# Kernel optimization log

Hardware: AMD Instinct MI355X
Metric: run time of the kernel (lower is better)

Reference implementation:

```python
"""Hybrid parallel-branch decoder trunk (2 layers, post-LN with DeepNorm scaling).

Each layer: one combined input projection of the residual stream x (B,S,D) whose
columns are partitioned among four causal token mixers, their Mamba-style SiLU
gate paths and four per-channel merge gates.
  A: multi-scale causal pooling mixer (4 channel groups, trailing windows 2/4/8/16)
  B: chunked spatial gating unit (gMLP, 8 head groups, 128x128 lower-triangular W_s)
  C: sliding-window grouped-query attention (window 128) with per-head sinks and a
     T5 relative-position bias table shared by all layers, in banded 128-blocks
  D: Conformer convolution module (GLU -> causal depthwise conv 31 -> LayerNorm ->
     swish)
Each branch output is multiplied by SiLU(gate path), projected to D_MODEL, scaled by
sigmoid merge gates and summed; one output projection follows, then
x <- LayerNorm(alpha * x + out).
Input x: (BATCH, SEQ, D_MODEL) float32. Output: (BATCH, SEQ, D_MODEL).
"""
import math
import jax, jax.numpy as jnp
from jax import lax
import numpy as np

D_MODEL = 2048
BATCH = 1
SEQ = 16384
DEPTH = 2

N_BRANCH = 4
BRANCH_W = 1024

POOL_W = BRANCH_W
POOL_WINDOWS = (2, 4, 8, 16)
POOL_GROUPS = len(POOL_WINDOWS)
POOL_GW = POOL_W // POOL_GROUPS

SGU_W = BRANCH_W
SGU_HEADS = 8
SGU_HD = SGU_W // SGU_HEADS
CHUNK = 128

N_Q_HEADS = 16
N_KV_HEADS = 2
Q_PER_KV = N_Q_HEADS // N_KV_HEADS
HEAD_DIM = 64
ATTN_W = N_Q_HEADS * HEAD_DIM
KV_W = N_KV_HEADS * HEAD_DIM
WINDOW = 128
BLOCK = 128
NUM_BUCKETS = 32
MAX_DISTANCE = 128

CONV_W = BRANCH_W
CONV_K = 31

ALPHA = (2 * DEPTH) ** 0.25
BETA = (8 * DEPTH) ** -0.25
LN_EPS = 1e-5

IN_SPLITS = (POOL_W, POOL_W,
             SGU_W, SGU_W, SGU_W,
             ATTN_W, KV_W, KV_W, ATTN_W,
             2 * CONV_W, CONV_W,
             N_BRANCH * D_MODEL)
D_IN = sum(IN_SPLITS)
SPLIT_POINTS = [int(p) for p in np.cumsum(IN_SPLITS)[:-1]]


def layer_norm(x, g, b):
    xf = x.astype(jnp.float32)
    mu = jnp.mean(xf, axis=-1, keepdims=True)
    var = jnp.mean(jnp.square(xf - mu), axis=-1, keepdims=True)
    y = (xf - mu) * lax.rsqrt(var + LN_EPS) * g.astype(jnp.float32) + b.astype(jnp.float32)
    return y.astype(x.dtype)


def t5_bucket(n):
    """Unidirectional T5 bucket of non-negative distance n (int32)."""
    max_exact = NUM_BUCKETS // 2
    nf = jnp.maximum(n, 1).astype(jnp.float32)
    large = max_exact + (jnp.log(nf / max_exact) / math.log(MAX_DISTANCE / max_exact)
                         * (NUM_BUCKETS - max_exact)).astype(jnp.int32)
    large = jnp.minimum(large, NUM_BUCKETS - 1)
    return jnp.where(n < max_exact, n, large)


def band_geometry():
    """Distance q-k inside a band [previous block | current block]: (BLOCK, 2*BLOCK)."""
    i = jnp.arange(BLOCK)[:, None]
    j = jnp.arange(2 * BLOCK)[None, :]
    return i + BLOCK - j


def relative_band_bias(rel_bias):
    """rel_bias (NUM_BUCKETS, N_Q_HEADS) -> (N_KV_HEADS, Q_PER_KV, BLOCK, 2*BLOCK)."""
    d = jnp.clip(band_geometry(), 0, WINDOW - 1)
    bias = rel_bias[t5_bucket(d)]
    bias = jnp.transpose(bias, (2, 0, 1)).astype(jnp.float32)
    return bias.reshape(N_KV_HEADS, Q_PER_KV, BLOCK, 2 * BLOCK)


def pool_mixer(xa, w_grp, scale):
    """xa (B,S,POOL_W): causal trailing-window mean minus token, per-group linear, scale."""
    b, s, _ = xa.shape
    xg = xa.reshape(b, s, POOL_GROUPS, POOL_GW)
    cs = jnp.cumsum(xg.astype(jnp.float32), axis=1)
    cs_pad = jnp.concatenate([jnp.zeros_like(cs[:, :1]), cs], axis=1)
    t = jnp.arange(s)[:, None]
    win = jnp.array(POOL_WINDOWS, dtype=jnp.int32)[None, :]
    lo = jnp.maximum(t + 1 - win, 0)
    cnt = jnp.minimum(t + 1, win).astype(jnp.float32)
    gidx = jnp.arange(POOL_GROUPS)[None, :]
    window_sum = cs - cs_pad[:, lo, gidx, :]
    pooled = (window_sum / cnt[None, :, :, None]).astype(xa.dtype)
    mix = pooled - xg
    y = jnp.einsum('bsgc,gcd->bsgd', mix, w_grp).reshape(b, s, POOL_W)
    return y * scale


def spatial_gating(u, v, ln_g, ln_b, w_s, b_s):
    """u, v (B,S,SGU_W); w_s (H,CHUNK,CHUNK) lower-triangular in use; b_s (H,CHUNK)."""
    b, s, _ = v.shape
    nc = s // CHUNK
    vn = layer_norm(v, ln_g, ln_b).reshape(b, nc, CHUNK, SGU_HEADS, SGU_HD)
    causal = jnp.tril(jnp.ones((CHUNK, CHUNK), dtype=bool))
    w = jnp.where(causal[None], w_s, jnp.zeros_like(w_s))
    sp = jnp.einsum('hts,bnshd->bnthd', w, vn) + jnp.transpose(b_s)[None, None, :, :, None]
    return u * sp.reshape(b, s, SGU_W)


def sliding_window_attention(q, k, v, sinks, band_bias):
    """q (B,S,ATTN_W), k/v (B,S,KV_W), sinks (N_Q_HEADS,), band_bias (Hkv,G,BLOCK,2B)."""
    b, s, _ = q.shape
    nb = s // BLOCK
    qb = q.reshape(b, nb, BLOCK, N_KV_HEADS, Q_PER_KV, HEAD_DIM)
    kb = k.reshape(b, nb, BLOCK, N_KV_HEADS, HEAD_DIM)
    vb = v.reshape(b, nb, BLOCK, N_KV_HEADS, HEAD_DIM)

    def band(t):
        prev = jnp.concatenate([jnp.zeros_like(t[:, :1]), t[:, :-1]], axis=1)
        return jnp.concatenate([prev, t], axis=2)

    k_band, v_band = band(kb), band(vb)
    logits = jnp.einsum('bnqhgd,bnkhd->bnhgqk', qb, k_band).astype(jnp.float32)
    logits = logits * (HEAD_DIM ** -0.5) + band_bias[None, None]
    d = band_geometry()
    in_window = (d >= 0) & (d < WINDOW)
    has_prev = (jnp.arange(nb)[:, None] > 0) | (jnp.arange(2 * BLOCK)[None, :] >= BLOCK)
    mask = in_window[None] & has_prev[:, None, :]
    logits = jnp.where(mask[None, :, None, None], logits, jnp.float32(-1e30))
    sink = jnp.broadcast_to(sinks.astype(jnp.float32).reshape(1, 1, N_KV_HEADS, Q_PER_KV, 1, 1),
                            logits.shape[:-1] + (1,))
    probs = jax.nn.softmax(jnp.concatenate([logits, sink], axis=-1), axis=-1)[..., :-1]
    o = jnp.einsum('bnhgqk,bnkhd->bnqhgd', probs.astype(v.dtype), v_band)
    return o.reshape(b, s, ATTN_W)


def conformer_conv(d_in, conv_w, conv_b, ln_g, ln_b):
    """d_in (B,S,2*CONV_W): GLU -> causal depthwise conv -> LayerNorm -> swish."""
    val, gate = jnp.split(d_in, 2, axis=-1)
    glu = val * jax.nn.sigmoid(gate)
    y = lax.conv_general_dilated(glu, conv_w[:, None, :], window_strides=(1,),
                                 padding=[(CONV_K - 1, 0)],
                                 dimension_numbers=('NWC', 'WIO', 'NWC'),
                                 feature_group_count=CONV_W) + conv_b
    return jax.nn.silu(layer_norm(y, ln_g, ln_b))


def setup_inputs(seed: int = 0) -> dict:
    key = jax.random.key(seed)
    ks = jax.random.split(key, 20)
    nrm = lambda k, shape: jax.random.normal(k, shape, dtype=jnp.float32)
    return {
        "x": nrm(ks[0], (BATCH, SEQ, D_MODEL)),
        "w_in": nrm(ks[1], (DEPTH, D_MODEL, D_IN)) * D_MODEL ** -0.5,
        "pool_w": nrm(ks[2], (DEPTH, POOL_GROUPS, POOL_GW, POOL_GW)) * POOL_GW ** -0.5,
        "pool_scale": 1.0 + 0.1 * nrm(ks[3], (DEPTH, POOL_W)),
        "sgu_ln_g": 1.0 + 0.1 * nrm(ks[4], (DEPTH, SGU_W)),
        "sgu_ln_b": 0.1 * nrm(ks[5], (DEPTH, SGU_W)),
        "sgu_w": nrm(ks[6], (DEPTH, SGU_HEADS, CHUNK, CHUNK)) * 0.5 * CHUNK ** -0.5,
        "sgu_b": 1.0 + 0.1 * nrm(ks[7], (DEPTH, SGU_HEADS, CHUNK)),
        "attn_sinks": 0.5 * nrm(ks[8], (DEPTH, N_Q_HEADS)),
        "rel_bias": 0.5 * nrm(ks[9], (NUM_BUCKETS, N_Q_HEADS)),
        "conv_w": nrm(ks[10], (DEPTH, CONV_K, CONV_W)) * CONV_K ** -0.5,
        "conv_b": 0.02 * nrm(ks[11], (DEPTH, CONV_W)),
        "conv_ln_g": 1.0 + 0.1 * nrm(ks[12], (DEPTH, CONV_W)),
        "conv_ln_b": 0.1 * nrm(ks[13], (DEPTH, CONV_W)),
        "w_branch": nrm(ks[14], (DEPTH, N_BRANCH, BRANCH_W, D_MODEL)) * BRANCH_W ** -0.5 * BETA,
        "w_out": nrm(ks[15], (DEPTH, D_MODEL, D_MODEL)) * D_MODEL ** -0.5 * BETA,
        "ln_g": 1.0 + 0.1 * nrm(ks[16], (DEPTH, D_MODEL)),
        "ln_b": 0.1 * nrm(ks[17], (DEPTH, D_MODEL)),
    }


def reference(x, w_in, pool_w, pool_scale, sgu_ln_g, sgu_ln_b, sgu_w, sgu_b, attn_sinks,
              rel_bias, conv_w, conv_b, conv_ln_g, conv_ln_b, w_branch, w_out, ln_g, ln_b):
    b, s, _ = x.shape
    band_bias = relative_band_bias(rel_bias)
    for l in range(DEPTH):
        h = jnp.einsum('bsd,de->bse', x, w_in[l])
        (a_in, a_gate, u, v, b_gate, q, k, vv, c_gate,
         d_in, d_gate, g_logits) = jnp.split(h, SPLIT_POINTS, axis=-1)

        y_a = pool_mixer(a_in, pool_w[l], pool_scale[l]) * jax.nn.silu(a_gate)
        y_b = spatial_gating(u, v, sgu_ln_g[l], sgu_ln_b[l], sgu_w[l], sgu_b[l]) * jax.nn.silu(b_gate)
        y_c = sliding_window_attention(q, k, vv, attn_sinks[l], band_bias) * jax.nn.silu(c_gate)
        y_d = conformer_conv(d_in, conv_w[l], conv_b[l], conv_ln_g[l], conv_ln_b[l]) * jax.nn.silu(d_gate)

        gates = jax.nn.sigmoid(g_logits.reshape(b, s, N_BRANCH, D_MODEL))
        branches = (y_a, y_b, y_c, y_d)
        merged = gates[:, :, 0] * jnp.einsum('bsc,cd->bsd', branches[0], w_branch[l, 0])
        for i in range(1, N_BRANCH):
            merged = merged + gates[:, :, i] * jnp.einsum('bsc,cd->bsd', branches[i], w_branch[l, i])
        out = jnp.einsum('bsd,de->bse', merged, w_out[l])
        x = layer_norm(ALPHA * x + out, ln_g[l], ln_b[l])
    return x
```

## Files before the change

kernel.hip:

```cpp
#include <hip/hip_runtime.h>
#include <hip/hip_cooperative_groups.h>
#include <cstdio>
namespace cg = cooperative_groups;

#define LAS __attribute__((address_space(3)))
typedef unsigned short bf16_t;
typedef short bf16x8 __attribute__((ext_vector_type(8)));
typedef float f32x4 __attribute__((ext_vector_type(4)));
typedef float f32x2 __attribute__((ext_vector_type(2)));
typedef unsigned u32x4 __attribute__((ext_vector_type(4)));
typedef unsigned u32x2 __attribute__((ext_vector_type(2)));

#ifndef N_LAUNCH_MODE
#define N_LAUNCH_MODE 1
#endif

constexpr int SEQ = 16384, DM = 2048, DIN = 18688, NMIX = 10496  , HMW = 8448  , HGW = 8192, DEPTH = 2;
constexpr int C_AIN = 0, C_AGATE = 1024, C_UG = 2048, C_V = 3072, C_Q = 4096, C_K = 5120, C_VV = 5248, C_CGATE = 5376, C_GLU = 6400, C_DGATE = 7424;
constexpr float LN_EPS = 1e-5f;
constexpr float ALPHA = 1.4142135623730951f;

constexpr size_t SZ_WIN = (size_t)DIN * DM * 2;
constexpr size_t WS_WIN = 0;
constexpr size_t WS_WB = WS_WIN + 2 * SZ_WIN;
// ... 52 lines not shown
    int nM, nN, nwg, G, c, limit;
    __device__ void init(int M, int N, int G_, int c_) { nM = M / BM; nN = N / BM; nwg = nM * nN; G = G_; c = c_; limit = nwg; }
    __device__ bool next(int i, Unit& u) const {
        const long L = (long)i * G + c; if (L >= limit) return false;
        int wgid = (int)L; { const int q = nwg / NXCD, r = nwg % NXCD, xcd = wgid % NXCD, off = wgid / NXCD; wgid = (xcd < r ? xcd * (q + 1) : r * (q + 1) + (xcd - r) * q) + off; }
        const int nig = WGM * nN, gid = wgid / nig, fm = gid * WGM, gsz = (nM - fm) < WGM ? (nM - fm) : WGM;
        u.pm = fm + ((wgid % nig) % gsz); u.pn = (wgid % nig) / gsz; return true;
    }
};
struct ExtraOrder {
    int pm, pn;
    __device__ bool next(int i, Unit& u) const { if (i != 0) return false; u.pm = pm; u.pn = pn; return true; }
};
struct PoolOrder {
    int G, c;
    __device__ bool next(int i, Unit& u) const { const int L = i * G + c; if (L >= 256) return false; u.pm = L; u.pn = L >> 6; return true; }
};
struct BrOrder {
    StaticOrder so;
    __device__ bool next(int i, Unit& u) const { Unit t; if (!so.next(i >> 2, t)) return false; const int b = i & 3; u.pm = b * 64 + t.pm; u.pn = b * 8 + t.pn; return true; }
};

template <bool ALIGN_EPI, bool SP2, class Epi, class Sched>
__device__ __forceinline__ void gemm_phase(LAS unsigned char* lds, const Gemm g, const Sched& S, const Epi& E) {
    int tid_ = threadIdx.x; OPAQUE_V(tid_); int K_ = g.K; OPAQUE_S(K_);
    const int tid = tid_, wid = __builtin_amdgcn_readfirstlane(tid >> 6), lane = tid & 63, wr = wid >> 2, wc = wid & 3, fr = lane & 15, fq = lane >> 4;
    const int K = K_, nt = K / BK;
    unsigned voffA[2], voffB[2];
#pragma unroll
    for (int i = 0; i < 2; ++i) { int R, C; stage_rc(tid * 16 + i * 8192, R, C); const int Rb = Epi::PERM ? ((R & ~31) + perm32(R & 31)) : R;
        voffA[i] = (unsigned)(R * K + C) * 2u; voffB[i] = (unsigned)(Rb * K + C) * 2u; }
    const size_t kstep = (size_t)(BK * 2);
    const size_t hstep = (size_t)HALF * K * 2;
    const size_t tstep = 2 * hstep;
    const unsigned ldsw = (unsigned)wid * 1024u;
    const int aoff = lds_byte(wr * 64 + fr, fq * 8), boff = lds_byte(wc * 32 + fr, fq * 8);
#define PG8_SA(b, h) (((b) * 2 + (h)) * HTB)
#define PG8_SB(b, h) ((4 + (b) * 2 + (h)) * HTB)
#define PG8_STAGE(bufoff, gbase, voff) do { _Pragma("unroll") for (int _i = 0; _i < 2; ++_i) \
        __builtin_amdgcn_global_load_lds((const unsigned*)((const char*)(gbase) + (voff)[_i]), (LAS unsigned*)(lds + (bufoff) + ldsw + _i * 8192), 16, 0, 0); } while (0)
#define PG8_LDA(dst, b, h) do { _Pragma("unroll") for (int m = 0; m < 4; ++m) _Pragma("unroll") for (int k = 0; k < 2; ++k) dst[m][k] = *(const LAS bf16x8*)(lds + PG8_SA(b, h) + aoff + m * 2048 + k * 1024); } while (0)
#define PG8_LDB(dst, b, h) do { _Pragma("unroll") for (int n = 0; n < 2; ++n) _Pragma("unroll") for (int k = 0; k < 2; ++k) dst[n][k] = *(const LAS bf16x8*)(lds + PG8_SB(b, h) + boff + n * 2048 + k * 1024); } while (0)
#define PG8_MMA(ai, bj, At, Bt) do { __builtin_amdgcn_s_setprio(1); _Pragma("unroll") for (int m = 0; m < 4; ++m) _Pragma("unroll") for (int n = 0; n < 2; ++n) _Pragma("unroll") for (int k = 0; k < 2; ++k) \
        acc[ai][bj][m][n] = __builtin_amdgcn_mfma_f32_16x16x32_bf16(Bt[n][k], At[m][k], acc[ai][bj][m][n], 0, 0, 0); __builtin_amdgcn_s_setprio(0); } while (0)
#define PG8_WAIT_V(n) asm volatile("s_waitcnt vmcnt(" #n ")" ::: "memory")
#define PG8_WAIT_L(n) asm volatile("s_waitcnt lgkmcnt(" #n ")" ::: "memory")
#define PG8_BAR __builtin_amdgcn_s_barrier()
#define PG8_SCHED __builtin_amdgcn_sched_barrier(0)
    Unit cur, nxt; int ui = 0;
    if (!S.next(0, cur)) return;
    f32x4 acc[2][2][4][2];
#pragma unroll
    for (int a = 0; a < 2; ++a)
#pragma unroll
        for (int b = 0; b < 2; ++b)
#pragma unroll
            for (int m = 0; m < 4; ++m)
#pragma unroll
                for (int n = 0; n < 2; ++n) acc[a][b][m][n] = (f32x4){0.f, 0.f, 0.f, 0.f};
    bf16x8 At[4][2], B0[2][2], B1[2][2];
    const char* cA = (const char*)g.A + (size_t)cur.pm * tstep; const char* cB = (const char*)g.Bt + (size_t)cur.pn * tstep;
    if constexpr (SP2) {
        PG8_STAGE(PG8_SB(0, 0), cB, voffB); PG8_STAGE(PG8_SB(0, 1), cB + hstep, voffB); PG8_STAGE(PG8_SA(0, 0), cA, voffA); PG8_STAGE(PG8_SA(0, 1), cA + hstep, voffA);
        if (wr == 1) PG8_BAR;
        PG8_WAIT_V(2); PG8_BAR;
        PG8_STAGE(PG8_SB(1, 0), cB + kstep, voffB); PG8_STAGE(PG8_SA(1, 0), cA + kstep, voffA); PG8_STAGE(PG8_SB(1, 1), cB + hstep + kstep, voffB);
        PG8_WAIT_V(6); PG8_BAR;
    } else {
        PG8_STAGE(PG8_SB(0, 0), cB, voffB); PG8_STAGE(PG8_SA(0, 0), cA, voffA); PG8_STAGE(PG8_SB(0, 1), cB + hstep, voffB); PG8_STAGE(PG8_SA(0, 1), cA + hstep, voffA);
        if (wr == 1) PG8_BAR;
        PG8_WAIT_V(4); PG8_BAR;
        PG8_STAGE(PG8_SB(1, 0), cB + kstep, voffB); PG8_STAGE(PG8_SA(1, 0), cA + kstep, voffA); PG8_STAGE(PG8_SB(1, 1), cB + hstep + kstep, voffB);
        PG8_WAIT_V(6); PG8_BAR;
    }
    for (;;) {
        const bool has_next = S.next(ui + 1, nxt);
        const char* nA = has_next ? (const char*)g.A + (size_t)nxt.pm * tstep : cA; const char* nB = has_next ? (const char*)g.Bt + (size_t)nxt.pn * tstep : cB;
        for (int t = 0; t < nt; t += 2) {
            const bool last = (t == nt - 2);
            const char* a1 = cA + (size_t)(t + 1) * kstep;
            const char* a2 = last ? nA : cA + (size_t)(t + 2) * kstep; const char* b2 = last ? nB : cB + (size_t)(t + 2) * kstep;
            const char* a3 = a2 + kstep; const char* b3 = b2 + kstep;
            if constexpr (SP2) {
            PG8_STAGE(PG8_SA(1, 1), a1 + hstep, voffA); PG8_SCHED; PG8_LDB(B0, 0, 0); PG8_LDB(B1, 0, 1); PG8_SCHED; PG8_LDA(At, 0, 0);
            PG8_WAIT_V(8); PG8_WAIT_L(0); PG8_BAR; PG8_MMA(0, 0, At, B0); PG8_MMA(0, 1, At, B1); PG8_BAR; PG8_SCHED;
            PG8_STAGE(PG8_SB(0, 0), b2, voffB); PG8_STAGE(PG8_SB(0, 1), b2 + hstep, voffB); PG8_STAGE(PG8_SA(0, 0), a2, voffA); PG8_SCHED; PG8_LDA(At, 0, 1);
            PG8_WAIT_V(8); PG8_WAIT_L(0); PG8_BAR; PG8_MMA(1, 0, At, B0); PG8_MMA(1, 1, At, B1); PG8_BAR; PG8_SCHED;
            PG8_STAGE(PG8_SA(0, 1), a2 + hstep, voffA); PG8_SCHED; PG8_LDB(B0, 1, 0); PG8_LDB(B1, 1, 1); PG8_SCHED; PG8_LDA(At, 1, 0);
            PG8_WAIT_V(8); PG8_WAIT_L(0); PG8_BAR; PG8_MMA(0, 0, At, B0); PG8_MMA(0, 1, At, B1); PG8_BAR; PG8_SCHED;
            PG8_STAGE(PG8_SB(1, 0), b3, voffB); PG8_STAGE(PG8_SB(1, 1), b3 + hstep, voffB); PG8_STAGE(PG8_SA(1, 0), a3, voffA); PG8_SCHED; PG8_LDA(At, 1, 1);
            PG8_WAIT_V(8); PG8_WAIT_L(0); PG8_BAR; PG8_MMA(1, 0, At, B0); PG8_MMA(1, 1, At, B1); PG8_BAR; PG8_SCHED;
            } else {
            PG8_LDB(B0, 0, 0); PG8_SCHED; PG8_LDA(At, 0, 0); PG8_STAGE(PG8_SA(1, 1), a1 + hstep, voffA);
            PG8_WAIT_L(8); PG8_BAR; PG8_WAIT_L(0); PG8_MMA(0, 0, At, B0); PG8_BAR; PG8_SCHED;
            PG8_LDB(B1, 0, 1); PG8_STAGE(PG8_SB(0, 0), b2, voffB);
            PG8_BAR; PG8_WAIT_L(0); PG8_MMA(0, 1, At, B1); PG8_BAR;
            PG8_LDA(At, 0, 1); PG8_STAGE(PG8_SA(0, 0), a2, voffA);
            PG8_BAR; PG8_WAIT_L(0); PG8_MMA(1, 0, At, B0); PG8_BAR; PG8_SCHED;
            PG8_STAGE(PG8_SB(0, 1), b2 + hstep, voffB);
            PG8_WAIT_V(6); PG8_BAR; PG8_MMA(1, 1, At, B1); PG8_BAR;
            PG8_LDB(B0, 1, 0); PG8_SCHED; PG8_LDA(At, 1, 0); PG8_STAGE(PG8_SA(0, 1), a2 + hstep, voffA);
            PG8_WAIT_L(8); PG8_BAR; PG8_WAIT_L(0); PG8_MMA(0, 0, At, B0); PG8_BAR; PG8_SCHED;
            PG8_LDB(B1, 1, 1); PG8_STAGE(PG8_SB(1, 0), b3, voffB);
            PG8_BAR; PG8_WAIT_L(0); PG8_MMA(0, 1, At, B1); PG8_BAR;
            PG8_LDA(At, 1, 1); PG8_STAGE(PG8_SA(1, 0), a3, voffA);
            PG8_BAR; PG8_WAIT_L(0); PG8_MMA(1, 0, At, B0); PG8_BAR; PG8_SCHED;
            PG8_STAGE(PG8_SB(1, 1), b3 + hstep, voffB);
            PG8_WAIT_V(6); PG8_BAR; PG8_MMA(1, 1, At, B1); PG8_BAR;
            }
        }
        if constexpr (ALIGN_EPI) { if (wr == 0) PG8_BAR; }
        E(acc, cur, wr, wc, fr, fq);
        if (!has_next) break;
        if (E.zero_after(cur))
#pragma unroll
        for (int a = 0; a < 2; ++a)
#pragma unroll
            for (int b = 0; b < 2; ++b)
#pragma unroll
                for (int m = 0; m < 4; ++m)
#pragma unroll
                    for (int n = 0; n < 2; ++n) acc[a][b][m][n] = (f32x4){0.f, 0.f, 0.f, 0.f};
        cur = nxt; cA = nA; cB = nB; ++ui;
        if constexpr (ALIGN_EPI) { if (wr == 1) PG8_BAR; }
    }
    PG8_WAIT_V(0);
    if constexpr (!ALIGN_EPI) { if (wr == 0) PG8_BAR; }
    PG8_BAR;
#undef PG8_SA
#undef PG8_SB
#undef PG8_STAGE
#undef PG8_LDA
#undef PG8_LDB
#undef PG8_MMA
#undef PG8_WAIT_V
#undef PG8_WAIT_L
#undef PG8_BAR
#undef PG8_SCHED
}

struct EpiH {
    static constexpr bool PERM = true, PROBE2X = true;
    bf16_t* HM; bf16_t* HG;
    __device__ __forceinline__ bool zero_after(const Unit&) const { return true; }
    __device__ __forceinline__ void operator()(f32x4 (&acc)[2][2][4][2], const Unit& u, int wr, int wc, int fr, int fq) const {
        const int pn = u.pn;
        int act = 0; float scale = 1.f; int colt;
        if (pn < 8) { colt = pn * 256; if (pn >= 4) act = 1; }
        else if (pn < 16) { colt = C_UG + (pn - 8) * 128; act = 3; }
        else if (pn < 20) colt = C_V + (pn - 16) * 256;
        else if (pn < 24) { colt = C_Q + (pn - 20) * 256; scale = 0.125f; }
        else if (pn < 25) colt = C_K;
        else if (pn < 29) { colt = C_CGATE + (pn - 25) * 256; act = 1; }
        else if (pn < 37) { colt = C_GLU + (pn - 29) * 128; act = 4; }
        else { colt = C_DGATE + (pn - 37) * 256; act = 1; }
        if (pn >= 41) {
            const int row0 = u.pm * BM + wr * 64 + fr, d0 = (pn - 41) * 64 + wc * 16 + 4 * fq;
#pragma unroll
            for (int ai = 0; ai < 2; ++ai)
#pragma unroll
                for (int m = 0; m < 4; ++m) { bf16_t* rowp = HG + (size_t)(row0 + ai * HALF + m * 16) * HGW + d0;
                    u32x2 w[4];
#pragma unroll
                    for (int jp = 0; jp < 2; ++jp) { float r[2][4];
#pragma unroll
                        for (int jj = 0; jj < 2; ++jj) { const int j = 2 * jp + jj; float e[4];
#pragma unroll
                            for (int i = 0; i < 4; ++i) e[i] = 1.0f + __expf(-fminf(fmaxf(acc[ai][i >> 1][m][i & 1][j], -30.f), 30.f));
                            r[jj][0] = e[1] * __builtin_amdgcn_rcpf(e[0]); r[jj][1] = e[2] * __builtin_amdgcn_rcpf(e[1]); r[jj][2] = e[3] * __builtin_amdgcn_rcpf(e[2]); r[jj][3] = __builtin_amdgcn_rcpf(e[3]); }
#pragma unroll
                        for (int k = 0; k < 4; ++k) { const unsigned pk = pk2(r[0][k], r[1][k]); if (jp == 0) w[k].x = pk; else w[k].y = pk; } }
#pragma unroll
                    for (int k = 0; k < 4; ++k) *(u32x2*)(rowp + k * 2048) = w[k];
// ... 78 lines not shown
        for (int ai = 0; ai < 2; ++ai)
#pragma unroll
            for (int m = 0; m < 4; ++m) { const size_t ro = (size_t)(row0 + ai * HALF + m * 16) * DM + col0;
#pragma unroll
                for (int bj = 0; bj < 2; ++bj)
#pragma unroll
                    for (int n = 0; n < 2; ++n) { const f32x4 xr = *(const f32x4*)(xres + ro + bj * HALF + n * 16);
                        *(f32x4*)(out + ro + bj * HALF + n * 16) = xr * ALPHA + acc[ai][bj][m][n]; } }
    }
};
}

__device__ __forceinline__ void p0_transpose_item(const float* W, int K, int N, bf16_t* WT, LAS float* scr, int item, int lane, const float* nscale = nullptr, bool gate_remap = false) {
    const int nblk = N / 32, kb = item / nblk, nb = item % nblk, k0 = 64 * kb, n0 = 32 * nb;
#pragma unroll 8
    for (int i = 0; i < 32; ++i) { const int kk = 2 * i + (lane >> 5); scr[kk * 33 + (lane & 31)] = W[(size_t)(k0 + kk) * N + n0 + (lane & 31)]; }
    asm volatile("s_waitcnt lgkmcnt(0)" ::: "memory");
    const int c = lane & 7;
#pragma unroll
    for (int j = 0; j < 4; ++j) { const int n = (lane >> 3) + 8 * j; const LAS float* s = scr + (8 * c) * 33 + n;
        const float sc = nscale ? nscale[n0 + n] : 1.0f;
        u32x4 o; o.x = pk2(s[0 * 33] * sc, s[1 * 33] * sc); o.y = pk2(s[2 * 33] * sc, s[3 * 33] * sc); o.z = pk2(s[4 * 33] * sc, s[5 * 33] * sc); o.w = pk2(s[6 * 33] * sc, s[7 * 33] * sc);
        int orow = n0 + n;
        if (gate_remap) {
            const int n_ = orow;
            if (n_ >= NMIX) { const int g = n_ - NMIX, i = g >> 11, d = g & 2047, dl = d & 63;
                orow = NMIX + (d >> 6) * 256 + 128 * (i >> 1) + 32 * (dl >> 4) + 8 * ((dl >> 2) & 3) + 4 * (i & 1) + (dl & 3); }
            else if (n_ >= 2048 && n_ < 3072) { const int ch = n_ - 2048; orow = (8 + (ch >> 7)) * 256 + (ch & 127); }
            else if (n_ >= 3072 && n_ < 4096) orow = 16 * 256 + (n_ - 3072);
            else if (n_ >= 4096 && n_ < 5120) { const int ch = n_ - 4096; orow = (8 + (ch >> 7)) * 256 + 128 + (ch & 127); }
            else if (n_ >= 7424 && n_ < 8448) { const int ch = n_ - 7424; orow = (29 + (ch >> 7)) * 256 + (ch & 127); }
            else if (n_ >= 8448 && n_ < 9472) { const int ch = n_ - 8448; orow = (29 + (ch >> 7)) * 256 + 128 + (ch & 127); } }
        *(u32x4*)(WT + (size_t)orow * K + k0 + 8 * c) = o; }
    asm volatile("s_waitcnt lgkmcnt(0)" ::: "memory");
}
__device__ __forceinline__ void phase_p0(KP p, LAS unsigned char* lds) {
    int tid_ = threadIdx.x; OPAQUE_V(tid_); const int tid = tid_, wid = tid >> 6, lane = tid & 63;
    LAS float* scr = (LAS float*)(lds + wid * 16384);
    const int gw = blockIdx.x * 8 + wid, NGW = gridDim.x * 8;
    constexpr int I_IN = 32 * 584, I_BR = 16 * 64, I_OUT = 32 * 64, I_PW = 4 * 8, PER_L = I_IN + 4 * I_BR + I_OUT + 4 * I_PW;
    for (int it = gw; it < 2 * PER_L; it += NGW) {
        const int l = it / PER_L; int r = it % PER_L;
        if (r < I_IN) { p0_transpose_item(p->in[1] + (size_t)l * DM * DIN, DM, DIN, (bf16_t*)(p->ws + WS_WIN + l * SZ_WIN), scr, r, lane, nullptr, true); continue; } r -= I_IN;
        if (r < 4 * I_BR) { const int i = r / I_BR; p0_transpose_item(p->in[14] + (size_t)(l * 4 + i) * 1024 * 2048, 1024, 2048, (bf16_t*)(p->ws + WS_WB) + (size_t)(l * 4 + i) * 2048 * 1024, scr, r % I_BR, lane); continue; } r -= 4 * I_BR;
        if (r < I_OUT) { p0_transpose_item(p->in[15] + (size_t)l * 2048 * 2048, 2048, 2048, (bf16_t*)(p->ws + WS_WO) + (size_t)l * 2048 * 2048, scr, r, lane); continue; } r -= I_OUT;
        { const int g = r / I_PW; p0_transpose_item(p->in[2] + (size_t)(l * 4 + g) * 256 * 256, 256, 256, (bf16_t*)(p->ws + WS_WP) + (size_t)(l * 4 + g) * 256 * 256, scr, r % I_PW, lane, p->in[3] + l * 1024 + g * 256); }
    }
    const float* x = p->in[0]; bf16_t* xb = (bf16_t*)(p->ws + WS_XB);
    const size_t n8 = (size_t)SEQ * DM / 8;
    for (size_t i = (size_t)blockIdx.x * 512 + tid; i < n8; i += (size_t)gridDim.x * 512) {
        const f32x4 a = *(const f32x4*)(x + i * 8), b = *(const f32x4*)(x + i * 8 + 4);
        u32x4 w; w.x = pk2(a[0], a[1]); w.y = pk2(a[2], a[3]); w.z = pk2(b[0], b[1]); w.w = pk2(b[2], b[3]);
        *(u32x4*)(xb + i * 8) = w;
    }
    __syncthreads();
}

__device__ __forceinline__ void attn_item(KP p, LAS unsigned char* lds, int l, int n, int hk) {
    int tid_ = threadIdx.x; OPAQUE_V(tid_);
    const int tid = tid_, wid = __builtin_amdgcn_readfirstlane(tid >> 6), lane = tid & 63, fr = lane & 15, fq = lane >> 4;
    const bf16_t* HM = (const bf16_t*)(p->ws + WS_HM);
    bf16_t* YC = (bf16_t*)(p->ws + WS_Y) + (size_t)2 * SEQ * 1024;
    LAS bf16_t* Ks = (LAS bf16_t*)lds;
    LAS unsigned* Vt32 = (LAS unsigned*)(lds + 36864);
    LAS float* bias = (LAS float*)(lds + 36864 + 35840);
    const int tokb = (n - 1) * 128;
    for (int idx = tid; idx < 2048; idx += 512) { const int key = idx >> 3, pc = idx & 7; const int tok = tokb + key;
        u32x4 v = (u32x4){0u, 0u, 0u, 0u}; if (tok >= 0) v = *(const u32x4*)(HM + (size_t)tok * HMW + C_K + hk * 64 + pc * 8);
        *(LAS u32x4*)(Ks + key * 72 + pc * 8) = v; }
    for (int idx = tid; idx < 1024; idx += 512) { const int p2 = idx & 127, dg = idx >> 7; const int tok0 = tokb + 2 * p2;
        u32x4 a = (u32x4){0u, 0u, 0u, 0u}, b = a;
        if (tok0 >= 0) { a = *(const u32x4*)(HM + (size_t)tok0 * HMW + C_VV + hk * 64 + dg * 8); b = *(const u32x4*)(HM + (size_t)(tok0 + 1) * HMW + C_VV + hk * 64 + dg * 8); }
        LAS unsigned* o = Vt32 + (dg * 8) * 140 + p2;
        o[0 * 140] = (a.x & 0xffffu) | (b.x << 16); o[1 * 140] = (a.x >> 16) | (b.x & 0xffff0000u);
        o[2 * 140] = (a.y & 0xffffu) | (b.y << 16); o[3 * 140] = (a.y >> 16) | (b.y & 0xffff0000u);
        o[4 * 140] = (a.z & 0xffffu) | (b.z << 16); o[5 * 140] = (a.z >> 16) | (b.z & 0xffff0000u);
        o[6 * 140] = (a.w & 0xffffu) | (b.w << 16); o[7 * 140] = (a.w >> 16) | (b.w & 0xffff0000u); }
    for (int idx = tid; idx < 768; idx += 512) Vt32[(idx / 12) * 140 + 128 + (idx % 12)] = 0u;
    for (int idx = tid; idx < 1024; idx += 512) { const int w = idx >> 7, d = idx & 127; bias[idx] = p->in[9][(int)T5_BUCKET[d] * 16 + hk * 8 + w]; }
    __syncthreads();
    const int h = hk * 8 + wid;
    const float sink = p->in[8][l * 16 + h];
    const LAS float* bh = bias + wid * 128;
    bf16x8 qn0, qn1;
    { const bf16_t* qrow = HM + (size_t)(n * 128 + fr) * HMW + C_Q + h * 64 + fq * 8; qn0 = *(const bf16x8*)qrow; qn1 = *(const bf16x8*)(qrow + 32); }
#pragma unroll 1
    for (int qt = 0; qt < 8; ++qt) {
        const int tok = n * 128 + qt * 16 + fr;
        const bf16x8 q0 = qn0, q1 = qn1;
        { const int tokn = n * 128 + (qt < 7 ? qt + 1 : qt) * 16 + fr; const bf16_t* qrow = HM + (size_t)tokn * HMW + C_Q + h * 64 + fq * 8; qn0 = *(const bf16x8*)qrow; qn1 = *(const bf16x8*)(qrow + 32); }
        u32x2 cg4[4];
#pragma unroll
        for (int dt = 0; dt < 4; ++dt) cg4[dt] = *(const u32x2*)(HM + (size_t)tok * HMW + C_CGATE + h * 64 + dt * 16 + fq * 4);
        f32x4 s[10];
#pragma unroll
        for (int k9 = 0; k9 < 9; ++k9) { const LAS bf16_t* kp = Ks + ((qt + k9) * 16 + fr) * 72 + fq * 8;
            f32x4 z = (f32x4){0.f, 0.f, 0.f, 0.f};
            z = mfma16(*(const LAS bf16x8*)kp, q0, z); z = mfma16(*(const LAS bf16x8*)(kp + 32), q1, z); s[k9] = z; }
        s[9] = (f32x4){0.f, 0.f, 0.f, 0.f};
        float mx = sink;
#pragma unroll
        for (int k9 = 0; k9 < 9; ++k9)
#pragma unroll
            for (int j = 0; j < 4; ++j) { const int dist = 128 - 16 * k9 + fr - fq * 4 - j; const int key = (qt + k9) * 16 + fq * 4 + j;
                const bool valid = (dist >= 0) && (dist < 128) && (n > 0 || key >= 128);
                const float lg = valid ? s[k9][j] + bh[dist & 127] : -1e30f; s[k9][j] = lg; mx = fmaxf(mx, lg); }
        mx = fmaxf(mx, __shfl_xor(mx, 16)); mx = fmaxf(mx, __shfl_xor(mx, 32));
        float sum = 0.f;
#pragma unroll
        for (int k9 = 0; k9 < 9; ++k9)
#pragma unroll
            for (int j = 0; j < 4; ++j) { const float e = __expf(s[k9][j] - mx); s[k9][j] = e; sum += e; }
        sum += __shfl_xor(sum, 16); sum += __shfl_xor(sum, 32); sum += __expf(sink - mx);
        const float inv = 1.0f / sum;
        f32x4 o[4];
#pragma unroll
        for (int dt = 0; dt < 4; ++dt) o[dt] = (f32x4){0.f, 0.f, 0.f, 0.f};
#pragma unroll
        for (int pr = 0; pr < 5; ++pr) {
            u32x4 pw; pw.x = pk2(s[2 * pr][0], s[2 * pr][1]); pw.y = pk2(s[2 * pr][2], s[2 * pr][3]); pw.z = pk2(s[2 * pr + 1][0], s[2 * pr + 1][1]); pw.w = pk2(s[2 * pr + 1][2], s[2 * pr + 1][3]);
            const bf16x8 pf = __builtin_bit_cast(bf16x8, pw);
#pragma unroll
            for (int dt = 0; dt < 4; ++dt) { const LAS unsigned* vp = Vt32 + (dt * 16 + fr) * 140 + (qt + 2 * pr) * 8 + fq * 2;
                const u32x2 lo = *(const LAS u32x2*)vp, hi = *(const LAS u32x2*)(vp + 8);
                u32x4 aw; aw.x = lo.x; aw.y = lo.y; aw.z = hi.x; aw.w = hi.y;
                o[dt] = mfma16(__builtin_bit_cast(bf16x8, aw), pf, o[dt]); } }
#pragma unroll
        for (int dt = 0; dt < 4; ++dt) { const int col = h * 64 + dt * 16 + fq * 4;
            const u32x2 gt = cg4[dt];
            u32x2 w; w.x = pk2(o[dt][0] * inv * bflo(gt.x), o[dt][1] * inv * bfhi(gt.x)); w.y = pk2(o[dt][2] * inv * bflo(gt.y), o[dt][3] * inv * bfhi(gt.y));
            *(u32x2*)(YC + (size_t)tok * 1024 + col) = w; }
    }
    __syncthreads();
}

__device__ __forceinline__ void sgu_item(KP p, LAS unsigned char* lds, int l, int n, int r) {
    int tid_ = threadIdx.x; OPAQUE_V(tid_);
    const int tid = tid_, wid = __builtin_amdgcn_readfirstlane(tid >> 6), lane = tid & 63, fr = lane & 15, fq = lane >> 4;
    const bf16_t* HM = (const bf16_t*)(p->ws + WS_HM);
    bf16_t* YB = (bf16_t*)(p->ws + WS_Y) + (size_t)1 * SEQ * 1024;
    LAS bf16_t* vnT = (LAS bf16_t*)lds;
    LAS unsigned* vnT32 = (LAS unsigned*)lds;
    LAS float* stats = (LAS float*)(lds + 139264);
    const float* lng = p->in[4] + l * 1024; const float* lnb = p->in[5] + l * 1024;
#pragma unroll 1
    for (int tb = 0; tb < 16; tb += 4) {
        u32x4 a[4], b[4];
#pragma unroll
        for (int q = 0; q < 4; ++q) { const bf16_t* row = HM + (size_t)(n * 128 + wid * 16 + tb + q) * HMW + C_V; a[q] = *(const u32x4*)(row + lane * 8); b[q] = *(const u32x4*)(row + 512 + lane * 8); }
        float mean[4], rstd[4];
#pragma unroll
        for (int q = 0; q < 4; ++q) { const float sm = ((bflo(a[q].x) + bfhi(a[q].x)) + (bflo(a[q].y) + bfhi(a[q].y))) + ((bflo(a[q].z) + bfhi(a[q].z)) + (bflo(a[q].w) + bfhi(a[q].w)))
                + ((bflo(b[q].x) + bfhi(b[q].x)) + (bflo(b[q].y) + bfhi(b[q].y))) + ((bflo(b[q].z) + bfhi(b[q].z)) + (bflo(b[q].w) + bfhi(b[q].w)));
            mean[q] = sm; }
#pragma unroll
        for (int o = 1; o < 64; o <<= 1) {
#pragma unroll
            for (int q = 0; q < 4; ++q) mean[q] += __shfl_xor(mean[q], o); }
#pragma unroll
        for (int q = 0; q < 4; ++q) { mean[q] *= (1.f / 1024.f); const float m = mean[q];
            const float d0 = bflo(a[q].x) - m, d1 = bfhi(a[q].x) - m, d2 = bflo(a[q].y) - m, d3 = bfhi(a[q].y) - m, d4 = bflo(a[q].z) - m, d5 = bfhi(a[q].z) - m, d6 = bflo(a[q].w) - m, d7 = bfhi(a[q].w) - m;
            const float e0 = bflo(b[q].x) - m, e1 = bfhi(b[q].x) - m, e2 = bflo(b[q].y) - m, e3 = bfhi(b[q].y) - m, e4 = bflo(b[q].z) - m, e5 = bfhi(b[q].z) - m, e6 = bflo(b[q].w) - m, e7 = bfhi(b[q].w) - m;
            rstd[q] = ((d0 * d0 + d1 * d1) + (d2 * d2 + d3 * d3)) + ((d4 * d4 + d5 * d5) + (d6 * d6 + d7 * d7)) + ((e0 * e0 + e1 * e1) + (e2 * e2 + e3 * e3)) + ((e4 * e4 + e5 * e5) + (e6 * e6 + e7 * e7)); }
#pragma unroll
        for (int o = 1; o < 64; o <<= 1) {
#pragma unroll
            for (int q = 0; q < 4; ++q) rstd[q] += __shfl_xor(rstd[q], o); }
        if (lane == 0) {
#pragma unroll
            for (int q = 0; q < 4; ++q) { stats[(wid * 16 + tb + q) * 2] = mean[q]; stats[(wid * 16 + tb + q) * 2 + 1] = rsqrtf(rstd[q] * (1.f / 1024.f) + LN_EPS); } }
    }
    __syncthreads();
    {
        {
            const float m0 = stats[4 * lane], r0 = stats[4 * lane + 1], m1 = stats[4 * lane + 2], r1 = stats[4 * lane + 3];
#pragma unroll 1
            for (int ib = 0; ib < 8; ib += 2) {
                u32x4 ra[2], rb[2];
#pragma unroll
                for (int it = 0; it < 2; ++it) { const int dg = wid + 8 * (ib + it); const bf16_t* row = HM + (size_t)(n * 128 + 2 * lane) * HMW + C_V + r * 512 + dg * 8;
                    ra[it] = *(const u32x4*)row; rb[it] = *(const u32x4*)(row + HMW); }
#pragma unroll
                for (int it = 0; it < 2; ++it) { const int dg = wid + 8 * (ib + it), d0 = dg * 8, col = r * 512 + d0;
                    const f32x4 g0 = *(const f32x4*)(lng + col), g1 = *(const f32x4*)(lng + col + 4), b0 = *(const f32x4*)(lnb + col), b1 = *(const f32x4*)(lnb + col + 4);
                    const u32x4 a = ra[it], b = rb[it];
                    const float av[8] = {bflo(a.x), bfhi(a.x), bflo(a.y), bfhi(a.y), bflo(a.z), bfhi(a.z), bflo(a.w), bfhi(a.w)};
                    const float bv[8] = {bflo(b.x), bfhi(b.x), bflo(b.y), bfhi(b.y), bflo(b.z), bfhi(b.z), bflo(b.w), bfhi(b.w)};
                    const float gv[8] = {g0[0], g0[1], g0[2], g0[3], g1[0], g1[1], g1[2], g1[3]};
                    const float cv[8] = {b0[0], b0[1], b0[2], b0[3], b1[0], b1[1], b1[2], b1[3]};
                    LAS unsigned* o = vnT32 + ((d0 >> 7) * 128 + (d0 & 127)) * 68 + lane;
#pragma unroll
                    for (int i = 0; i < 8; ++i) o[i * 68] = pk2((av[i] - m0) * r0 * gv[i] + cv[i], (bv[i] - m1) * r1 * gv[i] + cv[i]); }
            }
        }
        __syncthreads();
        const int hl = wid >> 1, th = wid & 1, h = 4 * r + hl;
        const float* wbase = p->in[6] + (size_t)(l * 8 + h) * 128 * 128;
#pragma unroll 1
        for (int tti = 0; tti < 4; ++tti) {
            const int t0 = (th * 4 + tti) * 16, t = t0 + fr;
            const int nks = (t0 >> 5) + 1;
            const size_t tok = (size_t)n * 128 + t;
            f32x4 w0[4], w1[4];
#pragma unroll
            for (int ks = 0; ks < 4; ++ks) { w0[ks] = (f32x4){0.f, 0.f, 0.f, 0.f}; w1[ks] = w0[ks];
                if (ks < nks) { const float* wp = wbase + t * 128 + ks * 32 + fq * 8; w0[ks] = *(const f32x4*)wp; w1[ks] = *(const f32x4*)(wp + 4); } }
            u32x2 uu[8];
#pragma unroll
            for (int dt = 0; dt < 8; ++dt) { const int col = h * 128 + dt * 16 + fq * 4; uu[dt] = *(const u32x2*)(HM + tok * HMW + C_UG + col); }
            const float bs = p->in[7][(l * 8 + h) * 128 + t];
            f32x4 acc[8];
#pragma unroll
            for (int dt = 0; dt < 8; ++dt) acc[dt] = (f32x4){0.f, 0.f, 0.f, 0.f};
#pragma unroll
            for (int ks = 0; ks < 4; ++ks) if (ks < nks) { const int s0 = ks * 32 + fq * 8;
                u32x4 bw;
                bw.x = pk2(s0 + 0 <= t ? w0[ks][0] : 0.f, s0 + 1 <= t ? w0[ks][1] : 0.f); bw.y = pk2(s0 + 2 <= t ? w0[ks][2] : 0.f, s0 + 3 <= t ? w0[ks][3] : 0.f);
                bw.z = pk2(s0 + 4 <= t ? w1[ks][0] : 0.f, s0 + 5 <= t ? w1[ks][1] : 0.f); bw.w = pk2(s0 + 6 <= t ? w1[ks][2] : 0.f, s0 + 7 <= t ? w1[ks][3] : 0.f);
                const bf16x8 bf = __builtin_bit_cast(bf16x8, bw);
#pragma unroll
                for (int dt = 0; dt < 8; ++dt) { const bf16x8 af = *(const LAS bf16x8*)(vnT + (hl * 128 + dt * 16 + fr) * 136 + s0);
                    acc[dt] = mfma16(af, bf, acc[dt]); } }
#pragma unroll
            for (int dt = 0; dt < 8; ++dt) { const int col = h * 128 + dt * 16 + fq * 4;
                u32x2 w; w.x = pk2((acc[dt][0] + bs) * bflo(uu[dt].x), (acc[dt][1] + bs) * bfhi(uu[dt].x));
                w.y = pk2((acc[dt][2] + bs) * bflo(uu[dt].y), (acc[dt][3] + bs) * bfhi(uu[dt].y));
                *(u32x2*)(YB + tok * 1024 + col) = w; }
        }
        __syncthreads();
    }
}

__device__ __forceinline__ f32x2 glu_at(const bf16_t* hm, int tok) {
    f32x2 g = (f32x2){0.f, 0.f};
    if (tok >= 0) { const unsigned va = *(const unsigned*)(hm + (size_t)tok * HMW + C_GLU); g = (f32x2){bflo(va), bfhi(va)}; }
    return g;
}
__device__ __forceinline__ void conv_item(KP p, LAS unsigned char* lds, int l, int tile) {
    int tid_ = threadIdx.x; OPAQUE_V(tid_);
    const int tid = tid_, wid = __builtin_amdgcn_readfirstlane(tid >> 6), lane = tid & 63;
    const bf16_t* HM = (const bf16_t*)(p->ws + WS_HM);
    bf16_t* YD = (bf16_t*)(p->ws + WS_Y) + (size_t)3 * SEQ * 1024;
    LAS float* ybuf = (LAS float*)lds;
    const int t0 = tile * 32, c0 = 2 * tid;
    const bf16_t* hm = HM + c0;
    f32x2 w[31];
#pragma unroll
    for (int j = 0; j < 31; ++j) w[j] = *(const f32x2*)(p->in[10] + (size_t)(l * 31 + j) * 1024 + c0);
    const f32x2 cb = *(const f32x2*)(p->in[11] + l * 1024 + c0);
    f32x2 g[34];
#pragma unroll
    for (int i = 0; i < 30; ++i) g[i] = glu_at(hm, t0 - 30 + i);
    unsigned nv[4];
#pragma unroll
    for (int q = 0; q < 4; ++q) nv[q] = *(const unsigned*)(hm + (size_t)(t0 + q) * HMW + C_GLU);
#pragma unroll 1
    for (int blk = 0; blk < 8; ++blk) {
#pragma unroll
        for (int q = 0; q < 4; ++q) g[30 + q] = (f32x2){bflo(nv[q]), bfhi(nv[q])};
        { const int tn = t0 + (blk < 7 ? blk + 1 : blk) * 4;
#pragma unroll
          for (int q = 0; q < 4; ++q) nv[q] = *(const unsigned*)(hm + (size_t)(tn + q) * HMW + C_GLU); }
        f32x2 y[4] = {cb, cb, cb, cb};
#pragma unroll
        for (int j = 0; j < 31; ++j)
#pragma unroll
            for (int q = 0; q < 4; ++q) y[q] += w[j] * g[q + j];
#pragma unroll
        for (int q = 0; q < 4; ++q) *(LAS f32x2*)(ybuf + (blk * 4 + q) * 1024 + c0) = y[q];
#pragma unroll
        for (int i = 0; i < 30; ++i) g[i] = g[i + 4];
    }
    __syncthreads();
    const float* lng = p->in[12] + l * 1024; const float* lnb = p->in[13] + l * 1024;
    for (int tt = 0; tt < 4; ++tt) { const int o = wid * 4 + tt; const size_t tok = (size_t)t0 + o;
        f32x4 v[4]; float sm = 0.f;
#pragma unroll
        for (int j = 0; j < 4; ++j) { v[j] = *(const LAS f32x4*)(ybuf + o * 1024 + lane * 4 + 256 * j); sm += (v[j][0] + v[j][1]) + (v[j][2] + v[j][3]); }
        const float mean = wave_sum(sm) * (1.f / 1024.f); float sq = 0.f;
#pragma unroll
        for (int j = 0; j < 4; ++j) { v[j] = v[j] - mean; sq += (v[j][0] * v[j][0] + v[j][1] * v[j][1]) + (v[j][2] * v[j][2] + v[j][3] * v[j][3]); }
        const float rstd = rsqrtf(wave_sum(sq) * (1.f / 1024.f) + LN_EPS);
#pragma unroll
        for (int j = 0; j < 4; ++j) { const int c = lane * 4 + 256 * j;
            const f32x4 gg = *(const f32x4*)(lng + c), bb = *(const f32x4*)(lnb + c);
            const u32x2 gt = *(const u32x2*)(HM + tok * HMW + C_DGATE + c);
            const f32x4 y = v[j] * rstd * gg + bb;
            u32x2 wv; wv.x = pk2(siluf_(y[0]) * bflo(gt.x), siluf_(y[1]) * bfhi(gt.x)); wv.y = pk2(siluf_(y[2]) * bflo(gt.y), siluf_(y[3]) * bfhi(gt.y));
            *(u32x2*)(YD + tok * 1024 + c) = wv; } }
    __syncthreads();
}

__device__ __forceinline__ void pool_item(KP p, int n) {
    int tid_ = threadIdx.x; OPAQUE_V(tid_); const int tid = tid_;
    const bf16_t* HM = (const bf16_t*)(p->ws + WS_HM);
    bf16_t* MIX = (bf16_t*)(p->ws + WS_MIX);
    const int c = (tid & 127) * 8, tq = tid >> 7, g = c >> 8, w = 2 << g;
    const int ts = n * 128 + tq * 32;
    float s[8];
#pragma unroll
    for (int i = 0; i < 8; ++i) s[i] = 0.f;
    for (int tau = 1; tau <= w; ++tau) { const int tok = ts - tau; if (tok >= 0) { const u32x4 a = *(const u32x4*)(HM + (size_t)tok * HMW + C_AIN + c);
            s[0] += bflo(a.x); s[1] += bfhi(a.x); s[2] += bflo(a.y); s[3] += bfhi(a.y); s[4] += bflo(a.z); s[5] += bfhi(a.z); s[6] += bflo(a.w); s[7] += bfhi(a.w); } }
#pragma unroll 1
    for (int tb = ts; tb < ts + 32; tb += 8) {
        u32x4 av[8], bv[8];
#pragma unroll
        for (int q = 0; q < 8; ++q) { const int t = tb + q; av[q] = *(const u32x4*)(HM + (size_t)t * HMW + C_AIN + c);
            bv[q] = (u32x4){0u, 0u, 0u, 0u}; if (t - w >= 0) bv[q] = *(const u32x4*)(HM + (size_t)(t - w) * HMW + C_AIN + c); }
#pragma unroll
        for (int q = 0; q < 8; ++q) { const int t = tb + q; const u32x4 a = av[q], b = bv[q];
            const float cur[8] = {bflo(a.x), bfhi(a.x), bflo(a.y), bfhi(a.y), bflo(a.z), bfhi(a.z), bflo(a.w), bfhi(a.w)};
            const float old[8] = {bflo(b.x), bfhi(b.x), bflo(b.y), bfhi(b.y), bflo(b.z), bfhi(b.z), bflo(b.w), bfhi(b.w)};
            const float rc = 1.0f / (float)(t + 1 < w ? t + 1 : w);
            float m[8];
#pragma unroll
            for (int i = 0; i < 8; ++i) { s[i] = s[i] + cur[i] - old[i]; m[i] = s[i] * rc - cur[i]; }
            u32x4 o; o.x = pk2(m[0], m[1]); o.y = pk2(m[2], m[3]); o.z = pk2(m[4], m[5]); o.w = pk2(m[6], m[7]);
            *(u32x4*)(MIX + ((size_t)g * SEQ + t) * 256 + (c & 255)) = o; }
    }
}

#ifndef GEMM_ALIGN
#define GEMM_ALIGN true
#endif
#ifndef GEMM_SP2
#define GEMM_SP2 true
#endif
constexpr int GEMM1_EXTRA = 64;
__device__ __forceinline__ void phase_mixers(KP p, LAS unsigned char* lds, int l) {
    for (int it = blockIdx.x; it < 1280; it += gridDim.x) {
        if (it < 256) sgu_item(p, lds, l, it >> 1, it & 1);
        else if (it < 512) attn_item(p, lds, l, (it - 256) >> 1, (it - 256) & 1);
        else if (it < 768) conv_item(p, lds, l, it - 512);
        else if (it < 832) {
            unsigned char* ws = p->ws;
            pg8::Gemm g{(const bf16_t*)(ws + WS_XB), (const bf16_t*)(ws + WS_WIN + l * SZ_WIN), SEQ, DIN, DM};
            pg8::ExtraOrder S{it - 768, DIN / 256 - 1};
            pg8::EpiH E{(bf16_t*)(ws + WS_HM), (bf16_t*)(ws + WS_HG)};
            pg8::gemm_phase<GEMM_ALIGN, GEMM_SP2>(lds, g, S, E);
        }
        else if (it < 960) pool_item(p, it - 832);
        else if (it < 1024) conv_item(p, lds, l, 256 + (it - 960));
        else if (it >= 1088) conv_item(p, lds, l, 320 + (it - 1088));
    }
}

__device__ __forceinline__ void phase_ln(KP p, int l) {
    int tid_ = threadIdx.x; OPAQUE_V(tid_); const int tid = tid_, wid = tid >> 6, lane = tid & 63;
    const float* lng = p->in[16] + l * DM; const float* lnb = p->in[17] + l * DM;
    bf16_t* xb = (bf16_t*)(p->ws + WS_XB);
    for (int row = blockIdx.x * 8 + wid; row < SEQ; row += gridDim.x * 8) {
        float* xr = p->out + (size_t)row * DM + lane * 4;
        f32x4 v[8]; float sm = 0.f;
#pragma unroll
        for (int j = 0; j < 8; ++j) { v[j] = *(const f32x4*)(xr + 256 * j); sm += (v[j][0] + v[j][1]) + (v[j][2] + v[j][3]); }
        const float mean = wave_sum(sm) * (1.f / DM); float sq = 0.f;
#pragma unroll
        for (int j = 0; j < 8; ++j) { v[j] = v[j] - mean; sq += (v[j][0] * v[j][0] + v[j][1] * v[j][1]) + (v[j][2] * v[j][2] + v[j][3] * v[j][3]); }
        const float rstd = rsqrtf(wave_sum(sq) * (1.f / DM) + LN_EPS);
#pragma unroll
        for (int j = 0; j < 8; ++j) { const int c = lane * 4 + 256 * j;
            const f32x4 y = v[j] * rstd * *(const f32x4*)(lng + c) + *(const f32x4*)(lnb + c);
            *(f32x4*)(xr + 256 * j) = y;
            if (l + 1 < DEPTH) { u32x2 wv; wv.x = pk2(y[0], y[1]); wv.y = pk2(y[2], y[3]); *(u32x2*)(xb + (size_t)row * DM + c) = wv; } }
    }
}


#define XB_TMO      128
#define XB_XCNT(j)  (256  + 64 * (j))
#define XB_XSUB(j)  (1280 + 64 * (j))
#define XB_XGEN(j)  (2304 + 64 * (j))
#define XB_TOP      3328
#define XB_TOPGEN   3392
#define XCD_BAR_WORDS 3456
#define XB_SPIN_CAP (1u << 18)
__device__ __forceinline__ unsigned xb_ld(unsigned* p)              { return __hip_atomic_load(p, __ATOMIC_RELAXED, __HIP_MEMORY_SCOPE_AGENT); }
__device__ __forceinline__ unsigned xb_add(unsigned* p, unsigned v) { return __hip_atomic_fetch_add(p, v, __ATOMIC_RELAXED, __HIP_MEMORY_SCOPE_AGENT); }
__device__ __forceinline__ unsigned xb_xcc_id() { return (unsigned)__builtin_amdgcn_s_getreg((3 << 11) | 20) & 0xFu; }
#define XB_SPIN(cond, bar) do { unsigned _sp = 0; while (cond) { __builtin_amdgcn_s_sleep(1); \
    if ((++_sp & 255u) == 0u) { if (xb_ld(&(bar)[XB_TMO])) break; if (_sp > XB_SPIN_CAP) { atomicAdd(&(bar)[XB_TMO], 1u); break; } } } } while (0)
struct XcdBarrier { unsigned* bar; unsigned x; volatile LAS unsigned* st; };
__device__ __forceinline__ XcdBarrier xcd_barrier_post(unsigned* bar, volatile LAS unsigned* st) {
    XcdBarrier b; b.bar = bar; b.x = xb_xcc_id(); b.st = st;
    if (threadIdx.x == 0) (void)xb_add(&bar[XB_XCNT(b.x)], 1u);
    return b;
}
__device__ __forceinline__ void xcd_barrier_complete(unsigned* bar, unsigned x, unsigned& nloc, unsigned& nx) {
    const unsigned G = gridDim.x * gridDim.y * gridDim.z;
    unsigned sum, cnt, mine, sp = 0u;
    for (;;) {
        sum = 0u; cnt = 0u; mine = 0u;
#pragma unroll
        for (unsigned j = 0; j < 16; ++j) { const unsigned c = xb_ld(&bar[XB_XCNT(j)]); sum += c; cnt += (c > 0u) ? 1u : 0u; mine = (j == x) ? c : mine; }
        if (sum == G) break;
        __builtin_amdgcn_s_sleep(1);
        if ((++sp & 255u) == 0u) { if (xb_ld(&bar[XB_TMO])) break; if (sp > XB_SPIN_CAP) { atomicAdd(&bar[XB_TMO], 1u); break; } }
    }
    nloc = mine > 0u ? mine : 1u; nx = cnt > 0u ? cnt : 1u;
}
__device__ __forceinline__ void xcd_barrier(const XcdBarrier& b) {
    asm volatile("s_waitcnt vmcnt(0)" ::: "memory");
    __syncthreads();
    if (threadIdx.x == 0) {
        unsigned* bar = b.bar;
        __builtin_amdgcn_s_waitcnt(0);
        unsigned nloc = b.st[0], nx = b.st[1];
        if (nloc == 0u) { xcd_barrier_complete(bar, b.x, nloc, nx); b.st[0] = nloc; b.st[1] = nx; }
        const unsigned old = xb_add(&bar[XB_XSUB(b.x)], 1u);
        const unsigned gen = old / nloc;
        if (old + 1u == (gen + 1u) * nloc) {
            __builtin_amdgcn_fence(__ATOMIC_RELEASE, "agent");
            asm volatile("s_waitcnt vmcnt(0)" ::: "memory");
            const unsigned og = xb_add(&bar[XB_TOP], 1u);
            const unsigned tg = og / nx;
            if (og + 1u == (tg + 1u) * nx) xb_add(&bar[XB_TOPGEN], 1u);
            else XB_SPIN(xb_ld(&bar[XB_TOPGEN]) == tg, bar);
            __builtin_amdgcn_fence(__ATOMIC_ACQUIRE, "agent");
            xb_add(&bar[XB_XGEN(b.x)], 1u);
            asm volatile("s_waitcnt vmcnt(0)" ::: "memory");
        } else {
            XB_SPIN(xb_ld(&bar[XB_XGEN(b.x)]) == gen, bar);
            __builtin_amdgcn_fence(__ATOMIC_ACQUIRE, "agent");
            asm volatile("s_waitcnt vmcnt(0)" ::: "memory");
        }
    }
// ... 108 lines not shown
```

Baseline: 3.717 ms.

## Use atomic work queue for mixer phase, merge SGU halves, precompute attention bias

```diff
diff --git a/kernel.hip b/kernel.hip
--- a/kernel.hip
+++ b/kernel.hip
@@ -158,13 +158,13 @@
             const char* a2 = last ? nA : cA + (size_t)(t + 2) * kstep; const char* b2 = last ? nB : cB + (size_t)(t + 2) * kstep;
             const char* a3 = a2 + kstep; const char* b3 = b2 + kstep;
             if constexpr (SP2) {
-            PG8_STAGE(PG8_SA(1, 1), a1 + hstep, voffA); PG8_SCHED; PG8_LDB(B0, 0, 0); PG8_LDB(B1, 0, 1); PG8_SCHED; PG8_LDA(At, 0, 0);
+            PG8_LDB(B0, 0, 0); PG8_LDB(B1, 0, 1); PG8_SCHED; PG8_LDA(At, 0, 0); PG8_STAGE(PG8_SA(1, 1), a1 + hstep, voffA);
             PG8_WAIT_V(8); PG8_WAIT_L(0); PG8_BAR; PG8_MMA(0, 0, At, B0); PG8_MMA(0, 1, At, B1); PG8_BAR; PG8_SCHED;
-            PG8_STAGE(PG8_SB(0, 0), b2, voffB); PG8_STAGE(PG8_SB(0, 1), b2 + hstep, voffB); PG8_STAGE(PG8_SA(0, 0), a2, voffA); PG8_SCHED; PG8_LDA(At, 0, 1);
+            PG8_LDA(At, 0, 1); PG8_STAGE(PG8_SB(0, 0), b2, voffB); PG8_STAGE(PG8_SB(0, 1), b2 + hstep, voffB); PG8_STAGE(PG8_SA(0, 0), a2, voffA);
             PG8_WAIT_V(8); PG8_WAIT_L(0); PG8_BAR; PG8_MMA(1, 0, At, B0); PG8_MMA(1, 1, At, B1); PG8_BAR; PG8_SCHED;
-            PG8_STAGE(PG8_SA(0, 1), a2 + hstep, voffA); PG8_SCHED; PG8_LDB(B0, 1, 0); PG8_LDB(B1, 1, 1); PG8_SCHED; PG8_LDA(At, 1, 0);
+            PG8_LDB(B0, 1, 0); PG8_LDB(B1, 1, 1); PG8_SCHED; PG8_LDA(At, 1, 0); PG8_STAGE(PG8_SA(0, 1), a2 + hstep, voffA);
             PG8_WAIT_V(8); PG8_WAIT_L(0); PG8_BAR; PG8_MMA(0, 0, At, B0); PG8_MMA(0, 1, At, B1); PG8_BAR; PG8_SCHED;
-            PG8_STAGE(PG8_SB(1, 0), b3, voffB); PG8_STAGE(PG8_SB(1, 1), b3 + hstep, voffB); PG8_STAGE(PG8_SA(1, 0), a3, voffA); PG8_SCHED; PG8_LDA(At, 1, 1);
+            PG8_LDA(At, 1, 1); PG8_STAGE(PG8_SB(1, 0), b3, voffB); PG8_STAGE(PG8_SB(1, 1), b3 + hstep, voffB); PG8_STAGE(PG8_SA(1, 0), a3, voffA);
             PG8_WAIT_V(8); PG8_WAIT_L(0); PG8_BAR; PG8_MMA(1, 0, At, B0); PG8_MMA(1, 1, At, B1); PG8_BAR; PG8_SCHED;
             } else {
             PG8_LDB(B0, 0, 0); PG8_SCHED; PG8_LDA(At, 0, 0); PG8_STAGE(PG8_SA(1, 1), a1 + hstep, voffA);
@@ -409,6 +409,11 @@
     const int h = hk * 8 + wid;
     const float sink = p->in[8][l * 16 + h];
     const LAS float* bh = bias + wid * 128;
+    float bv[9][4];
+#pragma unroll
+    for (int k9 = 0; k9 < 9; ++k9)
+#pragma unroll
+        for (int j = 0; j < 4; ++j) { const int dist = 128 - 16 * k9 + fr - fq * 4 - j; bv[k9][j] = (dist >= 0 && dist < 128) ? bh[dist & 127] : -1e30f; }
     bf16x8 qn0, qn1;
     { const bf16_t* qrow = HM + (size_t)(n * 128 + fr) * HMW + C_Q + h * 64 + fq * 8; qn0 = *(const bf16x8*)qrow; qn1 = *(const bf16x8*)(qrow + 32); }
 #pragma unroll 1
@@ -429,9 +434,9 @@
 #pragma unroll
         for (int k9 = 0; k9 < 9; ++k9)
 #pragma unroll
-            for (int j = 0; j < 4; ++j) { const int dist = 128 - 16 * k9 + fr - fq * 4 - j; const int key = (qt + k9) * 16 + fq * 4 + j;
-                const bool valid = (dist >= 0) && (dist < 128) && (n > 0 || key >= 128);
-                const float lg = valid ? s[k9][j] + bh[dist & 127] : -1e30f; s[k9][j] = lg; mx = fmaxf(mx, lg); }
+            for (int j = 0; j < 4; ++j) { float lg = s[k9][j] + bv[k9][j];
+                if (n == 0 && (qt + k9) * 16 + fq * 4 + j < 128) lg = -1e30f;
+                s[k9][j] = lg; mx = fmaxf(mx, lg); }
         mx = fmaxf(mx, __shfl_xor(mx, 16)); mx = fmaxf(mx, __shfl_xor(mx, 32));
         float sum = 0.f;
 #pragma unroll
@@ -461,7 +466,7 @@
     __syncthreads();
 }
 
-__device__ __forceinline__ void sgu_item(KP p, LAS unsigned char* lds, int l, int n, int r) {
+__device__ __forceinline__ void sgu_item(KP p, LAS unsigned char* lds, int l, int n) {
     int tid_ = threadIdx.x; OPAQUE_V(tid_);
     const int tid = tid_, wid = __builtin_amdgcn_readfirstlane(tid >> 6), lane = tid & 63, fr = lane & 15, fq = lane >> 4;
     const bf16_t* HM = (const bf16_t*)(p->ws + WS_HM);
@@ -498,7 +503,8 @@
             for (int q = 0; q < 4; ++q) { stats[(wid * 16 + tb + q) * 2] = mean[q]; stats[(wid * 16 + tb + q) * 2 + 1] = rsqrtf(rstd[q] * (1.f / 1024.f) + LN_EPS); } }
     }
     __syncthreads();
-    {
+#pragma unroll 1
+    for (int r = 0; r < 2; ++r) {
         {
             const float m0 = stats[4 * lane], r0 = stats[4 * lane + 1], m1 = stats[4 * lane + 2], r1 = stats[4 * lane + 3];
 #pragma unroll 1
@@ -655,21 +661,27 @@
 #define GEMM_SP2 true
 #endif
 constexpr int GEMM1_EXTRA = 64;
+constexpr int CW_QUEUE = 3584;
 __device__ __forceinline__ void phase_mixers(KP p, LAS unsigned char* lds, int l) {
-    for (int it = blockIdx.x; it < 1280; it += gridDim.x) {
-        if (it < 256) sgu_item(p, lds, l, it >> 1, it & 1);
-        else if (it < 512) attn_item(p, lds, l, (it - 256) >> 1, (it - 256) & 1);
-        else if (it < 768) conv_item(p, lds, l, it - 512);
-        else if (it < 832) {
+    unsigned* head = (unsigned*)(p->ws + WS_CTL) + CW_QUEUE + 64 * l;
+    volatile LAS unsigned* qslot = (volatile LAS unsigned*)(lds + LDS_BYTES - 64) + 8;
+    for (;;) {
+        __syncthreads();
+        if (threadIdx.x == 0) qslot[0] = __hip_atomic_fetch_add(head, 1u, __ATOMIC_RELAXED, __HIP_MEMORY_SCOPE_AGENT);
+        __syncthreads();
+        const int it = __builtin_amdgcn_readfirstlane((int)qslot[0]);
+        if (it >= 1088) break;
+        if (it < 64) {
             unsigned char* ws = p->ws;
             pg8::Gemm g{(const bf16_t*)(ws + WS_XB), (const bf16_t*)(ws + WS_WIN + l * SZ_WIN), SEQ, DIN, DM};
-            pg8::ExtraOrder S{it - 768, DIN / 256 - 1};
+            pg8::ExtraOrder S{it, DIN / 256 - 1};
             pg8::EpiH E{(bf16_t*)(ws + WS_HM), (bf16_t*)(ws + WS_HG)};
             pg8::gemm_phase<GEMM_ALIGN, GEMM_SP2>(lds, g, S, E);
         }
-        else if (it < 960) pool_item(p, it - 832);
-        else if (it < 1024) conv_item(p, lds, l, 256 + (it - 960));
-        else if (it >= 1088) conv_item(p, lds, l, 320 + (it - 1088));
+        else if (it < 192) sgu_item(p, lds, l, it - 64);
+        else if (it < 448) attn_item(p, lds, l, (it - 192) >> 1, (it - 192) & 1);
+        else if (it < 960) conv_item(p, lds, l, it - 448);
+        else pool_item(p, it - 960);
     }
 }
 
```

Measured after the change: 3.709 ms. About the same (-0.2%).
